# Kernel optimization log

Measured on AMD Instinct MI355X. Metric: run time of the kernel, lower is better.

## Reference

```python
"""Interleaved hybrid decoder trunk: 4 residual layers alternating two causal token mixers.

Layer i uses mixer (i mod 2): even layers run an S5-style complex-diagonal state-space
mixer, odd layers run MoBA-style block-sparse attention with learned block choice.
Each layer is: h <- h + OutProj( Mixer(InProj(RMSNorm(h))) * SiLU(gate) ), where the
single combined input projection yields the mixer's inputs and a SiLU gate path.

Input  x: (BATCH, SEQ, D_MODEL) float32
Output  : (BATCH, SEQ, D_MODEL) float32
"""
import jax, jax.numpy as jnp
from jax import lax
import numpy as np

D_MODEL = 1024
BATCH = 1
SEQ = 16384
DEPTH = 4

N_MIXERS = 2
N_SSM_LAYERS = (DEPTH + 1) // 2
N_ATTN_LAYERS = DEPTH // 2
SSM_WIDTH = D_MODEL
SSM_GROUP = 16
SSM_GROUPS = SSM_WIDTH // SSM_GROUP
SSM_STATE = 64
DT_MIN = 1e-3
DT_MAX = 1e-1
HEAD_DIM = 128
N_HEADS = D_MODEL // HEAD_DIM
ATTN_WIDTH = N_HEADS * HEAD_DIM
ROT_DIM = HEAD_DIM // 4
ROPE_THETA = 500000.0
MOBA_BLOCK = 256
MOBA_TOPK = 3
Q_CHUNK = 128
NORM_EPS = 1e-6


def rms_norm(x, g):
    xf = x.astype(jnp.float32)
    y = xf * lax.rsqrt(jnp.mean(xf * xf, axis=-1, keepdims=True) + NORM_EPS)
    return (y * g.astype(jnp.float32)).astype(x.dtype)


def partial_rotary(x, pos):
    half = ROT_DIM // 2
    inv_freq = ROPE_THETA ** (-(jnp.arange(half, dtype=jnp.float32) * 2.0) / ROT_DIM)
    ang = pos.astype(jnp.float32)[:, None] * inv_freq[None, :]
    cos, sin = jnp.cos(ang), jnp.sin(ang)
    xf = x.astype(jnp.float32)
    x1, x2, rest = xf[..., :half], xf[..., half:ROT_DIM], xf[..., ROT_DIM:]
    out = jnp.concatenate([x1 * cos - x2 * sin, x2 * cos + x1 * sin, rest], axis=-1)
    return out.astype(x.dtype)


def _complex_linear_combine(e1, e2):
    a1r, a1i, b1r, b1i = e1
    a2r, a2i, b2r, b2i = e2
    ar = a2r * a1r - a2i * a1i
    ai = a2r * a1i + a2i * a1r
    br = a2r * b1r - a2i * b1i + b2r
    bi = a2r * b1i + a2i * b1r + b2i
    return (ar, ai, br, bi)


def s5_mixer(h, w_in, a_re, a_im, log_dt, b_re, b_im, c_re, c_im, d_skip, w_glu, b_glu, w_out):
    bsz, seq, _ = h.shape
    proj = h @ w_in
    u, z = proj[..., :SSM_WIDTH], proj[..., SSM_WIDTH:]
    uf = u.astype(jnp.float32)
    ug = uf.reshape(bsz, seq, SSM_GROUPS, SSM_GROUP)
    dt = jnp.exp(log_dt.astype(jnp.float32))[:, None]
    lr, li = a_re.astype(jnp.float32), a_im.astype(jnp.float32)
    mag = jnp.exp(lr * dt)
    ab_re, ab_im = mag * jnp.cos(li * dt), mag * jnp.sin(li * dt)
    den = lr * lr + li * li
    nr, ni = ab_re - 1.0, ab_im
    f_re = (nr * lr + ni * li) / den
    f_im = (ni * lr - nr * li) / den
    bu_re = jnp.einsum('blgc,gpc->blgp', ug, b_re.astype(jnp.float32))
    bu_im = jnp.einsum('blgc,gpc->blgp', ug, b_im.astype(jnp.float32))
    in_re = f_re * bu_re - f_im * bu_im
    in_im = f_re * bu_im + f_im * bu_re
    a_re_t = jnp.broadcast_to(ab_re, in_re.shape)
    a_im_t = jnp.broadcast_to(ab_im, in_re.shape)
    _, _, s_re, s_im = lax.associative_scan(
        _complex_linear_combine, (a_re_t, a_im_t, in_re, in_im), axis=1)
    y = (jnp.einsum('blgp,gcp->blgc', s_re, c_re.astype(jnp.float32))
         - jnp.einsum('blgp,gcp->blgc', s_im, c_im.astype(jnp.float32)))
    y = y.reshape(bsz, seq, SSM_WIDTH) + d_skip.astype(jnp.float32) * uf
    y = jax.nn.gelu(y)
    y = y * jax.nn.sigmoid(y @ w_glu.astype(jnp.float32) + b_glu.astype(jnp.float32))
    y = y.astype(h.dtype) * jax.nn.silu(z)
    return y @ w_out


def moba_mixer(h, w_in, q_gain, k_gain, w_out):
    bsz, seq, _ = h.shape
    proj = h @ w_in
    q, k, v, z = jnp.split(proj, 4, axis=-1)

    def heads(t):
        return t.reshape(bsz, seq, N_HEADS, HEAD_DIM).transpose(0, 2, 1, 3)

    pos = jnp.arange(seq)
    q = partial_rotary(rms_norm(heads(q), q_gain), pos)
    k = partial_rotary(rms_norm(heads(k), k_gain), pos)
    v = heads(v)
    n_blocks = -(-seq // MOBA_BLOCK)
    pad = n_blocks * MOBA_BLOCK - seq
    k_pad = jnp.pad(k, ((0, 0), (0, 0), (0, pad), (0, 0)))
    v_pad = jnp.pad(v, ((0, 0), (0, 0), (0, pad), (0, 0)))
    k_blocks = k_pad.reshape(bsz, N_HEADS, n_blocks, MOBA_BLOCK, HEAD_DIM)
    v_blocks = v_pad.reshape(bsz, N_HEADS, n_blocks, MOBA_BLOCK, HEAD_DIM)
    k_mean = jnp.mean(k_blocks.astype(jnp.float32), axis=3)
    top_k = min(MOBA_TOPK, n_blocks)
    scale = HEAD_DIM ** -0.5
    b_idx = jnp.arange(bsz)[:, None, None, None]
    h_idx = jnp.arange(N_HEADS)[None, :, None, None]
    blk_ids = jnp.arange(n_blocks)
    key_off = jnp.arange(MOBA_BLOCK)

    def chunk(c):
        start = c * Q_CHUNK
        qc = lax.dynamic_slice_in_dim(q, start, Q_CHUNK, axis=2).astype(jnp.float32)
        own = start // MOBA_BLOCK
        q_pos = start + jnp.arange(Q_CHUNK)
        gate = jnp.einsum('bhqd,bhnd->bhqn', qc, k_mean)
        gate = jnp.where(blk_ids[None, None, None, :] < own, gate, -jnp.inf)
        _, sel = lax.top_k(gate, top_k)
        sel_valid = sel < own
        k_sel = k_blocks[b_idx, h_idx, sel].astype(jnp.float32)
        v_sel = v_blocks[b_idx, h_idx, sel].astype(jnp.float32)
        s_sel = jnp.einsum('bhqd,bhqnkd->bhqnk', qc, k_sel) * scale
        s_sel = jnp.where(sel_valid[..., None], s_sel, -jnp.inf)
        k_own = lax.dynamic_slice_in_dim(k_pad, own * MOBA_BLOCK, MOBA_BLOCK, axis=2).astype(jnp.float32)
        v_own = lax.dynamic_slice_in_dim(v_pad, own * MOBA_BLOCK, MOBA_BLOCK, axis=2).astype(jnp.float32)
        s_own = jnp.einsum('bhqd,bhkd->bhqk', qc, k_own) * scale
        causal = (own * MOBA_BLOCK + key_off)[None, :] <= q_pos[:, None]
        s_own = jnp.where(causal, s_own, -jnp.inf)
        logits = jnp.concatenate(
            [s_own, s_sel.reshape(bsz, N_HEADS, Q_CHUNK, top_k * MOBA_BLOCK)], axis=-1)
        p = jax.nn.softmax(logits, axis=-1)
        p_own = p[..., :MOBA_BLOCK]
        p_sel = p[..., MOBA_BLOCK:].reshape(bsz, N_HEADS, Q_CHUNK, top_k, MOBA_BLOCK)
        o = (jnp.einsum('bhqk,bhkd->bhqd', p_own, v_own)
             + jnp.einsum('bhqnk,bhqnkd->bhqd', p_sel, v_sel))
        return o.astype(h.dtype)

    out = lax.map(chunk, jnp.arange(seq // Q_CHUNK))
    out = out.transpose(1, 0, 3, 2, 4).reshape(bsz, seq, ATTN_WIDTH)
    return (out * jax.nn.silu(z)) @ w_out


def setup_inputs(seed: int = 0) -> dict:
    key = jax.random.key(seed)
    ks = jax.random.split(key, 20)
    f32 = jnp.float32
    na, nb = N_SSM_LAYERS, N_ATTN_LAYERS
    G, P, C = SSM_GROUPS, SSM_STATE, SSM_GROUP
    x = jax.random.normal(ks[0], (BATCH, SEQ, D_MODEL), f32)
    norm_g = 1.0 + 0.02 * jax.random.normal(ks[1], (DEPTH, D_MODEL), f32)
    ssm_w_in = jax.random.normal(ks[2], (na, D_MODEL, 2 * SSM_WIDTH), f32) * D_MODEL ** -0.5
    ssm_a_re = -0.5 + 0.01 * jax.random.normal(ks[3], (na, G, P), f32)
    ssm_a_im = (jnp.pi * jnp.arange(P, dtype=f32))[None, None, :] + 0.01 * jax.random.normal(ks[4], (na, G, P), f32)
    ssm_log_dt = jax.random.uniform(ks[5], (na, G), f32, minval=float(np.log(DT_MIN)), maxval=float(np.log(DT_MAX)))
    ssm_b_re = jax.random.normal(ks[6], (na, G, P, C), f32) * (2 * C) ** -0.5
    ssm_b_im = jax.random.normal(ks[7], (na, G, P, C), f32) * (2 * C) ** -0.5
    ssm_c_re = jax.random.normal(ks[8], (na, G, C, P), f32) * P ** -0.5
    ssm_c_im = jax.random.normal(ks[9], (na, G, C, P), f32) * P ** -0.5
    ssm_d = jax.random.normal(ks[10], (na, SSM_WIDTH), f32)
    ssm_w_glu = jax.random.normal(ks[11], (na, SSM_WIDTH, SSM_WIDTH), f32) * SSM_WIDTH ** -0.5
    ssm_b_glu = 0.01 * jax.random.normal(ks[12], (na, SSM_WIDTH), f32)
    ssm_w_out = jax.random.normal(ks[13], (na, SSM_WIDTH, D_MODEL), f32) * SSM_WIDTH ** -0.5
    attn_w_in = jax.random.normal(ks[14], (nb, D_MODEL, 4 * ATTN_WIDTH), f32) * D_MODEL ** -0.5
    attn_q_gain = 1.0 + 0.02 * jax.random.normal(ks[15], (nb, HEAD_DIM), f32)
    attn_k_gain = 1.0 + 0.02 * jax.random.normal(ks[16], (nb, HEAD_DIM), f32)
    attn_w_out = jax.random.normal(ks[17], (nb, ATTN_WIDTH, D_MODEL), f32) * ATTN_WIDTH ** -0.5
    return {"x": x, "norm_g": norm_g, "ssm_w_in": ssm_w_in, "ssm_a_re": ssm_a_re,
            "ssm_a_im": ssm_a_im, "ssm_log_dt": ssm_log_dt, "ssm_b_re": ssm_b_re,
            "ssm_b_im": ssm_b_im, "ssm_c_re": ssm_c_re, "ssm_c_im": ssm_c_im,
            "ssm_d": ssm_d, "ssm_w_glu": ssm_w_glu, "ssm_b_glu": ssm_b_glu,
            "ssm_w_out": ssm_w_out, "attn_w_in": attn_w_in, "attn_q_gain": attn_q_gain,
            "attn_k_gain": attn_k_gain, "attn_w_out": attn_w_out}


def reference(x, norm_g, ssm_w_in, ssm_a_re, ssm_a_im, ssm_log_dt, ssm_b_re, ssm_b_im,
              ssm_c_re, ssm_c_im, ssm_d, ssm_w_glu, ssm_b_glu, ssm_w_out,
              attn_w_in, attn_q_gain, attn_k_gain, attn_w_out):
    h = x
    for i in range(DEPTH):
        hn = rms_norm(h, norm_g[i])
        j = i // N_MIXERS
        if i % N_MIXERS == 0:
            y = s5_mixer(hn, ssm_w_in[j], ssm_a_re[j], ssm_a_im[j], ssm_log_dt[j],
                         ssm_b_re[j], ssm_b_im[j], ssm_c_re[j], ssm_c_im[j], ssm_d[j],
                         ssm_w_glu[j], ssm_b_glu[j], ssm_w_out[j])
        else:
            y = moba_mixer(hn, attn_w_in[j], attn_q_gain[j], attn_k_gain[j], attn_w_out[j])
        h = h + y
    return h
```

## Files before the change

### kernel.hip

```cpp
#include <hip/hip_runtime.h>
#include <hip/hip_cooperative_groups.h>
#include <cstdio>
#include <cstdint>
namespace cg = cooperative_groups;

#define LAS __attribute__((address_space(3)))
typedef unsigned short bf16_t;
typedef short bf16x8 __attribute__((ext_vector_type(8)));
typedef short s16x4 __attribute__((ext_vector_type(4)));
typedef float f32x2 __attribute__((ext_vector_type(2)));
typedef float f32x4 __attribute__((ext_vector_type(4)));
typedef float f32x16 __attribute__((ext_vector_type(16)));
typedef unsigned u32x2 __attribute__((ext_vector_type(2)));
typedef unsigned u32x4 __attribute__((ext_vector_type(4)));
typedef __bf16 bf16v2 __attribute__((ext_vector_type(2)));

__device__ __forceinline__ unsigned pk2(float lo, float hi) { f32x2 v = {lo, hi}; bf16v2 b = __builtin_convertvector(v, bf16v2); return __builtin_bit_cast(unsigned, b); }
__device__ __forceinline__ float bflo(unsigned w) { return __uint_as_float(w << 16); }
__device__ __forceinline__ float bfhi(unsigned w) { return __uint_as_float(w & 0xffff0000u); }
__device__ __forceinline__ float sigmoidf_(float x) { return 1.0f / (1.0f + __expf(-x)); }
__device__ __forceinline__ float gelu_tanh(float y) { const float t = 0.7978845608028654f * (y + 0.044715f * y * y * y); const float e = __expf(2.0f * t); const float th = 1.0f - 2.0f / (e + 1.0f); return 0.5f * y * (1.0f + th); }

__device__ __forceinline__ int tid_l() { int t = threadIdx.x; asm volatile("" : "+v"(t)); return t; }
__device__ __forceinline__ int sg_l(int v) { v = __builtin_amdgcn_readfirstlane(v); asm volatile("" : "+s"(v)); return v; }
constexpr int L = 16384, DM = 1024, NH = 8, HD = 128, NBLK = 64;
constexpr size_t MiB = 1u << 20;
constexpr size_t WS_CTL = 0, WS_BAR = 16 * 1024, WS_KMEAN = 256 * 1024;
constexpr int LDS_BARST = 146432;
constexpr size_t WS_W = 1 * MiB, WS_TAB = 11 * MiB, WS_XN = 21 * MiB, WS_BIG = 53 * MiB;
constexpr size_t WS_U = WS_BIG, WS_Z = WS_BIG + 32 * MiB, WS_YG = WS_BIG + 64 * MiB, WS_Y2 = WS_BIG + 96 * MiB;
constexpr size_t WS_P1 = 181 * MiB, WS_P2 = 213 * MiB, WS_SLOC = 181 * MiB, WS_SIN = 213 * MiB;
constexpr size_t WS_LPART = 245 * MiB, WS_ROPE = 247 * MiB, WS_EP = 249 * MiB, WS_END = 251 * MiB;
constexpr int EP_STRIDE = 19 * 64 * 2;
constexpr int TAB_STRIDE = 147456;
constexpr int LIST_PER_HEAD = 516096;
__host__ __device__ __forceinline__ int list_off(int n) { return 16128 * n - 128 * n * (n - 1); }
constexpr int LDS_BYTES = 147456;
constexpr float NORM_EPS = 1e-6f;

namespace pg8 {
constexpr int BM = 256, BK = 64, HALF = 128, HTB = HALF * BK * 2, STAGE_BYTES = 8 * HTB, NXCD = 8, WGM = 8;
__host__ __device__ __forceinline__ int lds_byte(int r, int c) { const int st = (r >> 4) * 2 + (c >> 5), rr = r & 15, cc = c & 31, ob = rr * 64 + cc * 2; return st * 1024 + (ob ^ (((ob >> 9) & 1) << 5)); }
// ... 4 lines not shown
struct StaticOrder {
    int nM, nN, nwg, G, c;
    __host__ __device__ void init(int M, int N, int G_, int c_) { nM = M / BM; nN = N / BM; nwg = nM * nN; G = G_; c = c_; }
    __host__ __device__ bool next(int i, Unit& u) const {
        const long Lx = (long)i * G + c; if (Lx >= nwg) return false;
        int wgid = (int)Lx; { const int q = nwg / NXCD, r = nwg % NXCD, xcd = wgid % NXCD, off = wgid / NXCD; wgid = (xcd < r ? xcd * (q + 1) : r * (q + 1) + (xcd - r) * q) + off; }
        const int nig = WGM * nN, gid = wgid / nig, fm = gid * WGM, gsz = (nM - fm) < WGM ? (nM - fm) : WGM;
        u.pm = fm + ((wgid % nig) % gsz); u.pn = (wgid % nig) / gsz; return true;
    }
    __device__ __forceinline__ void a_ready(const Unit&) const {}
    __device__ __forceinline__ void done(const Unit&) const {}
};

struct EpiStore {
    static constexpr bool PERM = true, AFTER_DRAIN = false;
    bf16_t* O; int ldc; int split_cols; size_t split_stride;
    __device__ __forceinline__ void operator()(const f32x4 (&acc)[2][2][4][2], const Unit& u, int wr, int wc, int fr, int fq) const {
        const int row0 = u.pm * BM + wr * 64 + fr; int colt = u.pn * BM; bf16_t* base = O;
        if (split_cols) { const int t = colt / split_cols; base += (size_t)t * split_stride; colt -= t * split_cols; }
        const int col0 = colt + wc * 32 + 8 * fq;
#pragma unroll
        for (int ai = 0; ai < 2; ++ai)
#pragma unroll
            for (int m = 0; m < 4; ++m) { bf16_t* rowp = base + (size_t)(row0 + ai * HALF + m * 16) * ldc + col0;
#pragma unroll
                for (int bj = 0; bj < 2; ++bj) { const f32x4 v0 = acc[ai][bj][m][0], v1 = acc[ai][bj][m][1];
                    u32x4 w; w.x = pk2(v0[0], v0[1]); w.y = pk2(v0[2], v0[3]); w.z = pk2(v1[0], v1[1]); w.w = pk2(v1[2], v1[3]);
                    *(u32x4*)(rowp + bj * HALF) = w; } }
    }
};
struct EpiGlu {
    static constexpr bool PERM = true, AFTER_DRAIN = false;
    const bf16_t* YG; const bf16_t* Z; const float* bias; bf16_t* O;
    __device__ __forceinline__ void operator()(const f32x4 (&acc)[2][2][4][2], const Unit& u, int wr, int wc, int fr, int fq) const {
        const int row0 = u.pm * BM + wr * 64 + fr; const int col0 = u.pn * BM + wc * 32 + 8 * fq;
#pragma unroll
        for (int bj = 0; bj < 2; ++bj) {
            const f32x4 b0 = *(const f32x4*)(bias + col0 + bj * HALF), b1 = *(const f32x4*)(bias + col0 + bj * HALF + 4);
#pragma unroll
            for (int ai = 0; ai < 2; ++ai)
#pragma unroll
// ... 4 lines not shown
                    float r[8];
#pragma unroll
                    for (int q = 0; q < 4; ++q) {
                        const float a0 = q < 2 ? v0[2 * q] : v1[2 * q - 4], a1 = q < 2 ? v0[2 * q + 1] : v1[2 * q - 3];
                        const float y0 = bflo(yv[q]), y1 = bfhi(yv[q]), z0 = bflo(zv[q]), z1 = bfhi(zv[q]);
                        r[2 * q] = y0 * sigmoidf_(a0) * (z0 * sigmoidf_(z0)); r[2 * q + 1] = y1 * sigmoidf_(a1) * (z1 * sigmoidf_(z1));
                    }
                    u32x4 w; w.x = pk2(r[0], r[1]); w.y = pk2(r[2], r[3]); w.z = pk2(r[4], r[5]); w.w = pk2(r[6], r[7]);
                    *(u32x4*)(O + off) = w;
                }
        }
    }
};
struct EpiRes {
    static constexpr bool PERM = true, AFTER_DRAIN = false;
    const float* base; float* out;
    __device__ __forceinline__ void operator()(const f32x4 (&acc)[2][2][4][2], const Unit& u, int wr, int wc, int fr, int fq) const {
        const int row0 = u.pm * BM + wr * 64 + fr; const int col0 = u.pn * BM + wc * 32 + 8 * fq;
#pragma unroll
        for (int ai = 0; ai < 2; ++ai)
#pragma unroll
            for (int m = 0; m < 4; ++m)
#pragma unroll
                for (int bj = 0; bj < 2; ++bj) {
                    const size_t off = (size_t)(row0 + ai * HALF + m * 16) * DM + col0 + bj * HALF;
                    const f32x4 a0 = *(const f32x4*)(base + off), a1 = *(const f32x4*)(base + off + 4);
                    *(f32x4*)(out + off) = a0 + acc[ai][bj][m][0]; *(f32x4*)(out + off + 4) = a1 + acc[ai][bj][m][1];
                }
    }
};

template <class Epi, class Sched, bool ALIGN_EPI = false, bool SP2 = false>
__device__ __forceinline__ void gemm_phase(LAS unsigned char* lds, const Gemm g, const Sched& S, const Epi& E) {
    const int tid = tid_l(), wid = __builtin_amdgcn_readfirstlane(tid >> 6), lane = tid & 63, wr = wid >> 2, wc = wid & 3, fr = lane & 15, fq = lane >> 4;
    const int K = g.K, nt = K / BK;
    unsigned voffA[2], voffB[2];
#pragma unroll
    for (int i = 0; i < 2; ++i) { int R, C; stage_rc(tid * 16 + i * 8192, R, C); const int Rb = Epi::PERM ? ((R & ~31) + perm32(R & 31)) : R;
        voffA[i] = (unsigned)(R * K + C) * 2u; voffB[i] = (unsigned)(Rb * K + C) * 2u; }
    const size_t kstep = (size_t)(BK * 2);
    const size_t hstep = (size_t)HALF * K * 2;
    const size_t tstep = 2 * hstep;
    const unsigned ldsw = (unsigned)wid * 1024u;
// ... 106 lines not shown

struct Args { const float* in[18]; float* out; unsigned char* ws; };
typedef const __attribute__((address_space(4))) Args* ArgsP;
__device__ __forceinline__ ArgsP launder(ArgsP p) { asm volatile("" : "+s"(p)); return p; }

#define MFMA16(a, b, c) __builtin_amdgcn_mfma_f32_16x16x32_bf16((a), (b), (c), 0, 0, 0)
#define MFMA32(a, b, c) __builtin_amdgcn_mfma_f32_32x32x16_bf16((a), (b), (c), 0, 0, 0)

__device__ __forceinline__ float wave_sum(float v) {
#pragma unroll
    for (int o = 1; o < 64; o <<= 1) v += __shfl_xor(v, o);
    return v;
}

__device__ __forceinline__ int head_perm(int x) { const int pos = x & 127; return (x & ~127) + (pos & 3) * 32 + (pos >> 2); }
template <int MODE>
__device__ __forceinline__ void transpose_item(const float* W, int K, int N, bf16_t* WT, float* scr, int item, int lane) {
    const int nblk = N / 32, kb = item / nblk, nb = item % nblk, k0 = 64 * kb, n0 = 32 * nb;
#pragma unroll 8
    for (int i = 0; i < 32; ++i) { const int kk = 2 * i + (lane >> 5); int sk = k0 + kk, sn = n0 + (lane & 31);
        if (MODE == 1 && sn >= 3072) sn = head_perm(sn);
        if (MODE == 2) sk = head_perm(sk);
        scr[kk * 33 + (lane & 31)] = W[(size_t)sk * N + sn]; }
    __builtin_amdgcn_wave_barrier(); asm volatile("s_waitcnt lgkmcnt(0)" ::: "memory");
    const int c = lane & 7;
#pragma unroll
    for (int j = 0; j < 4; ++j) { const int n = (lane >> 3) + 8 * j; const float* s = scr + (8 * c) * 33 + n;
        u32x4 o; o.x = pk2(s[0 * 33], s[1 * 33]); o.y = pk2(s[2 * 33], s[3 * 33]); o.z = pk2(s[4 * 33], s[5 * 33]); o.w = pk2(s[6 * 33], s[7 * 33]);
        *(u32x4*)(WT + (size_t)(n0 + n) * K + k0 + 8 * c) = o; }
    asm volatile("s_waitcnt lgkmcnt(0)" ::: "memory"); __builtin_amdgcn_wave_barrier();
}

__device__ __forceinline__ void ssm_tables(ArgsP a, int j, int g, unsigned char* smem, unsigned char* tab) {
    float* Epow = (float*)smem;
    float* Bb = Epow + 17 * 64 * 2;
    float* Cc = Bb + 64 * 16 * 2;
    float* Fp = Cc + 16 * 64 * 2;
    float* Km = Fp + 128;
// ... 69 lines not shown
        if (n == 18) { const double nr = cr - 1.0, ni = ci, den = lr * lr + li * li; cr = (nr * lr + ni * li) / den; ci = (ni * lr - nr * li) / den; }
        epb[(size_t)jg * EP_STRIDE + (n * 64 + p) * 2] = (float)cr; epb[(size_t)jg * EP_STRIDE + (n * 64 + p) * 2 + 1] = (float)ci;
    }
}
__device__ __forceinline__ void prep_phase(ArgsP a, int layer, const float* h, unsigned char* smem) {
    const int tid = tid_l(), lane = tid & 63, wave = tid >> 6, G = sg_l(gridDim.x), bid = sg_l(blockIdx.x);
    unsigned char* ws = a->ws;
    const int j = layer >> 1;
    if ((layer & 1) == 0) {
        for (int g = bid; g < 64; g += G) ssm_tables(a, j, g, smem, ws + WS_TAB + (size_t)g * TAB_STRIDE);
    }
    __syncthreads();
    float* scr = (float*)(smem + wave * 16384);
    const int gw = bid * 8 + wave, NGW = G * 8;
    bf16_t* Wb = (bf16_t*)(ws + WS_W);
    if ((layer & 1) == 0) {
        const float* w_in = a->in[2] + (size_t)j * 1024 * 2048; const float* w_glu = a->in[11] + (size_t)j * 1024 * 1024; const float* w_out = a->in[13] + (size_t)j * 1024 * 1024;
        for (int it = gw; it < 2048; it += NGW) {
            if (it < 1024) transpose_item<0>(w_in, 1024, 2048, Wb, scr, it, lane);
            else if (it < 1536) transpose_item<0>(w_glu, 1024, 1024, Wb + 2048 * 1024, scr, it - 1024, lane);
            else transpose_item<0>(w_out, 1024, 1024, Wb + 3072 * 1024, scr, it - 1536, lane);
        }
    } else {
        const float* w_in = a->in[14] + (size_t)j * 1024 * 4096; const float* w_out = a->in[17] + (size_t)j * 1024 * 1024;
        for (int it = gw; it < 2560; it += NGW) {
            if (it < 2048) transpose_item<1>(w_in, 1024, 4096, Wb, scr, it, lane);
            else transpose_item<2>(w_out, 1024, 1024, Wb + 4096 * 1024, scr, it - 2048, lane);
        }
    }
    const float* gain = a->in[1] + layer * 1024;
    bf16_t* XN = (bf16_t*)(ws + WS_XN);
    f32x4 gv[4];
#pragma unroll
    for (int q = 0; q < 4; ++q) gv[q] = *(const f32x4*)(gain + 4 * lane + 256 * q);
    for (int m = gw; m < L; m += NGW) {
        const f32x4* xr = (const f32x4*)(h + (size_t)m * DM) + lane;
        f32x4 v[4]; float s = 0.f;
#pragma unroll
        for (int q = 0; q < 4; ++q) { v[q] = xr[64 * q]; s += (v[q].x * v[q].x + v[q].y * v[q].y) + (v[q].z * v[q].z + v[q].w * v[q].w); }
        const float rstd = rsqrtf(wave_sum(s) * (1.f / DM) + NORM_EPS);
        u32x2* o8 = (u32x2*)(XN + (size_t)m * DM) + lane;
#pragma unroll
        for (int q = 0; q < 4; ++q) { u32x2 w; w.x = pk2(v[q].x * rstd * gv[q].x, v[q].y * rstd * gv[q].y); w.y = pk2(v[q].z * rstd * gv[q].z, v[q].w * rstd * gv[q].w); o8[64 * q] = w; }
    }
}

__device__ __forceinline__ void ssm_s1(ArgsP a, unsigned char* smem) {
    const int tid = tid_l(), lane = tid & 63, wave = tid >> 6, G = sg_l(gridDim.x);
    unsigned char* ws = a->ws;
    const bf16_t* U = (const bf16_t*)(ws + WS_U); float* SL = (float*)(ws + WS_SLOC);
    for (int unit = sg_l(blockIdx.x); unit < 256; unit += G) {
        const int g = unit >> 2, qtr = unit & 3;
        __syncthreads();
        { const u32x4* src = (const u32x4*)(ws + WS_TAB + (size_t)g * TAB_STRIDE + 16384); u32x4* dst = (u32x4*)smem;
          for (int e = tid; e < 4096; e += 512) dst[e] = src[e]; }
        __syncthreads();
#pragma unroll 1
        for (int nt = 0; nt < 2; ++nt) {
            const int chunk0 = qtr * 256 + wave * 32 + nt * 16, n = lane & 15;
            bf16x8 B[8];
#pragma unroll
            for (int ks = 0; ks < 8; ++ks) B[ks] = *(const bf16x8*)(U + (size_t)((chunk0 + n) * 16 + ks * 2 + (lane >> 5)) * DM + g * 16 + ((lane >> 4) & 1) * 8);
#pragma unroll
            for (int mt = 0; mt < 8; ++mt) {
                f32x4 acc = {0.f, 0.f, 0.f, 0.f};
// ... 73 lines not shown
                *(u32x2*)(YG + off) = w;
                asm volatile("" ::: "memory");
            }
        }
    }
}

constexpr int QK_STRIDE = 4096;
constexpr int KL_STRIDE = 272, VL_STRIDE = 520, VT_OFF = 256 * KL_STRIDE;

__device__ __forceinline__ void attn_a1(ArgsP a, int j, unsigned char* smem, int dry) {
    const int tid = tid_l(), G = sg_l(gridDim.x);
    unsigned char* ws = a->ws;
    bf16_t* QKVZ = (bf16_t*)(ws + WS_BIG); const float* rope = (const float*)(ws + WS_ROPE); float* kmean = (float*)(ws + WS_KMEAN);
    if (sg_l(blockIdx.x) == 0) ((unsigned*)(ws + WS_CTL))[tid] = 0u;
    const int seg = tid & 15, rg = tid >> 4;
    const float* qg = a->in[15] + j * 128 + seg * 8; const float* kg = a->in[16] + j * 128 + seg * 8;
    float gq[8], gk[8];
#pragma unroll
    for (int i = 0; i < 8; ++i) { gq[i] = qg[i]; gk[i] = kg[i]; }
    float* red = (float*)(smem + 72 * 1024);
    for (int unit = sg_l(blockIdx.x); unit < 512; unit += G) {
        const int h = unit & 7, b = unit >> 3;
        float ksum[8];
#pragma unroll
        for (int i = 0; i < 8; ++i) ksum[i] = 0.f;
        __syncthreads();
        for (int ps = 0; ps < 8; ++ps) {
            const int t = b * 256 + ps * 32 + rg;
            float cs[8], sn[8];
            if (seg < 4) {
#pragma unroll
                for (int i = 0; i < 8; ++i) { const f32x2 r = *(const f32x2*)(rope + ((size_t)t * 16 + (seg & 1) * 8 + i) * 2); cs[i] = r.x; sn[i] = r.y; }
            }
#pragma unroll
            for (int which = 0; which < 2; ++which) {
                bf16_t* p = QKVZ + (size_t)t * QK_STRIDE + which * 1024 + h * 128 + seg * 8;
                const u32x4 raw = *(const u32x4*)p;
                float x[8];
#pragma unroll
                for (int q = 0; q < 4; ++q) { x[2 * q] = bflo(raw[q]); x[2 * q + 1] = bfhi(raw[q]); }
                float ss = 0.f;
#pragma unroll
                for (int i = 0; i < 8; ++i) ss += x[i] * x[i];
                ss += __shfl_xor(ss, 1); ss += __shfl_xor(ss, 2); ss += __shfl_xor(ss, 4); ss += __shfl_xor(ss, 8);
                const float rstd = rsqrtf(ss * (1.f / 128.f) + NORM_EPS);
#pragma unroll
                for (int i = 0; i < 8; ++i) x[i] = x[i] * rstd * (which == 0 ? gq[i] : gk[i]);
                float y[8];
#pragma unroll
                for (int i = 0; i < 8; ++i) {
                    const float o = __shfl_xor(x[i], 2);
                    y[i] = x[i];
                    if (seg < 2) y[i] = x[i] * cs[i] - o * sn[i];
                    else if (seg < 4) y[i] = x[i] * cs[i] + o * sn[i];
                }
                u32x4 w; w.x = pk2(y[0], y[1]); w.y = pk2(y[2], y[3]); w.z = pk2(y[4], y[5]); w.w = pk2(y[6], y[7]);
                if (!dry) *(u32x4*)p = w;
                if (which == 1) {
#pragma unroll
                    for (int i = 0; i < 8; ++i) ksum[i] += y[i];
                }
            }
            { const int key = ps * 32 + rg; const u32x4 raw = *(const u32x4*)(QKVZ + (size_t)t * QK_STRIDE + 2048 + h * 128 + seg * 8);
              *(u32x4*)(smem + key * KL_STRIDE + seg * 16) = raw; }
        }
#pragma unroll
        for (int i = 0; i < 8; ++i) red[rg * 128 + seg * 8 + i] = ksum[i];
        __syncthreads();
        if (tid < 128) { float s = 0.f;
#pragma unroll
            for (int r = 0; r < 32; ++r) s += red[r * 128 + tid];
            if (!dry) kmean[((size_t)h * 64 + b) * 128 + tid] = s * (1.f / 256.f); }
        for (int e = tid; e < 4096; e += 512) {
            const int d = e & 127, ko = e >> 7, key0 = ko * 8;
            unsigned short v[8];
#pragma unroll
            for (int i = 0; i < 8; ++i) v[i] = *(const unsigned short*)(smem + (key0 + i) * KL_STRIDE + d * 2);
            u32x4 w; w.x = v[0] | ((unsigned)v[1] << 16); w.y = v[2] | ((unsigned)v[3] << 16); w.z = v[4] | ((unsigned)v[5] << 16); w.w = v[6] | ((unsigned)v[7] << 16);
            if (!dry) *(u32x4*)(QKVZ + (size_t)(b * 256 + 2 * d + (key0 >> 7)) * QK_STRIDE + 2048 + h * 128 + (key0 & 127)) = w;
        }
    }
}

__device__ __forceinline__ bool gate_better(float v, int i, float w, int k) { return v > w || (v == w && i < k); }
#define TOP3_INSERT(s_, n_) do { const float _s = (s_); const int _n = (n_); \
    const bool _b1 = gate_better(_s, _n, v1, i1), _b2 = gate_better(_s, _n, v2, i2), _b3 = gate_better(_s, _n, v3, i3); \
    const float _nv3 = _b2 ? v2 : (_b3 ? _s : v3); const int _ni3 = _b2 ? i2 : (_b3 ? _n : i3); \
    const float _nv2 = _b1 ? v1 : (_b2 ? _s : v2); const int _ni2 = _b1 ? i1 : (_b2 ? _n : i2); \
    const float _nv1 = _b1 ? _s : v1; const int _ni1 = _b1 ? _n : i1; \
    v1 = _nv1; i1 = _ni1; v2 = _nv2; i2 = _ni2; v3 = _nv3; i3 = _ni3; } while (0)
__device__ __forceinline__ void attn_a2(ArgsP a, unsigned char* smem, int dry) {
    const int tid = tid_l(), lane = tid & 63, wave = tid >> 6, G = sg_l(gridDim.x), r = lane & 31, hh = lane >> 5;
// ... 280 lines not shown
#define PH(b) ((PH_MASK >> (b)) & 1)
#ifndef REP_MASK
#define REP_MASK 0
#endif
#ifndef XSYNC
#define XSYNC 0
#endif
#define REP(b) for (int _r = 0; _r < 1 + ((REP_MASK >> (b)) & 1); ++_r)
__global__ void __launch_bounds__(512, 2) hybrid_fwd(Args a_unused) {
    extern __shared__ __attribute__((aligned(16))) unsigned char smem[];
    cg::grid_group grid = cg::this_grid();
    LAS unsigned char* lds = (LAS unsigned char*)smem;
    const ArgsP ap = (ArgsP)__builtin_amdgcn_kernarg_segment_ptr();
    if (threadIdx.x < 2) ((volatile LAS unsigned*)(lds + LDS_BARST))[threadIdx.x] = 0u;
    __syncthreads();
    const XcdBarrier xbar = xcd_barrier_post((unsigned*)(ap->ws + WS_BAR), (volatile LAS unsigned*)(lds + LDS_BARST));

#define a launder(ap)
#define ws (launder(ap)->ws)
#define Wb ((bf16_t*)(ws + WS_W))
#define XN ((bf16_t*)(ws + WS_XN))
    REP(0) if (PH(0)) pre0_phase(a);
    grid.sync();
    for (int _x = 0; _x < XSYNC; ++_x) xcd_barrier(xbar);
    REP(0) if (PH(0)) prep_phase(a, 0, a->in[0], smem);
    xcd_barrier(xbar);
#pragma unroll 1
    for (int layer = 0; layer < 4; ++layer) {
        const int j = layer >> 1;
        if ((layer & 1) == 0) {
            REP(1) if (PH(1)) { pg8::Gemm g{XN, Wb, L, 2048, 1024}; pg8::StaticOrder S; S.init(L, 2048, sg_l(gridDim.x), sg_l(blockIdx.x));
              pg8::EpiStore E{(bf16_t*)(ws + WS_U), 1024, 1024, (size_t)(WS_Z - WS_U) / 2};
              pg8::gemm_phase<pg8::EpiStore, pg8::StaticOrder, true, true>(lds, g, S, E); }
            xcd_barrier(xbar);
            REP(2) if (PH(2)) ssm_s1(a, smem);
            xcd_barrier(xbar);
            REP(3) if (PH(3)) ssm_s2(a, j, smem);
            xcd_barrier(xbar);
            REP(4) if (PH(4)) ssm_s3(a, j, smem);
            xcd_barrier(xbar);
            REP(5) if (PH(5)) { pg8::Gemm g{(const bf16_t*)(ws + WS_YG), Wb + 2048 * 1024, L, 1024, 1024}; pg8::StaticOrder S; S.init(L, 1024, sg_l(gridDim.x), sg_l(blockIdx.x));
              pg8::EpiGlu E{(const bf16_t*)(ws + WS_YG), (const bf16_t*)(ws + WS_Z), a->in[12] + j * 1024, (bf16_t*)(ws + WS_Y2)};
              pg8::gemm_phase<pg8::EpiGlu, pg8::StaticOrder, true, true>(lds, g, S, E); }
            xcd_barrier(xbar);
            REP(6) if (PH(6)) { pg8::Gemm g{(const bf16_t*)(ws + WS_Y2), Wb + 3072 * 1024, L, 1024, 1024}; pg8::StaticOrder S; S.init(L, 1024, sg_l(gridDim.x), sg_l(blockIdx.x));
              pg8::EpiRes E{layer == 0 ? a->in[0] : (const float*)a->out, a->out};
              pg8::gemm_phase<pg8::EpiRes, pg8::StaticOrder, true, true>(lds, g, S, E); }
            xcd_barrier(xbar);
        } else {
            REP(7) if (PH(7)) { pg8::Gemm g{XN, Wb, L, 4096, 1024}; pg8::StaticOrder S; S.init(L, 4096, sg_l(gridDim.x), sg_l(blockIdx.x));
              pg8::EpiStore E{(bf16_t*)(ws + WS_BIG), 4096, 0, 0};
              pg8::gemm_phase<pg8::EpiStore, pg8::StaticOrder, true, true>(lds, g, S, E); }
            xcd_barrier(xbar);
            REP(8) if (PH(8)) attn_a1(a, j, smem, sg_l(_r == 0 && ((REP_MASK >> 8) & 1)));
            xcd_barrier(xbar);
            REP(9) if (PH(9)) attn_a2(a, smem, sg_l(_r == 0 && ((REP_MASK >> 9) & 1)));
            xcd_barrier(xbar);
            REP(10) if (PH(10)) attn_a3(a, j, smem);
            xcd_barrier(xbar);
            REP(11) if (PH(11)) attn_a4(a, j, smem, sg_l(_r == 0 && ((REP_MASK >> 11) & 1)));
            xcd_barrier(xbar);
            REP(12) if (PH(12)) { pg8::Gemm g{XN, Wb + 4096 * 1024, L, 1024, 1024}; pg8::StaticOrder S; S.init(L, 1024, sg_l(gridDim.x), sg_l(blockIdx.x));
              pg8::EpiRes E{layer == 0 ? a->in[0] : (const float*)a->out, a->out};
              pg8::gemm_phase<pg8::EpiRes, pg8::StaticOrder, true, true>(lds, g, S, E); }
            xcd_barrier(xbar);
        }
        if (layer < 3) { REP(13) if (PH(13)) prep_phase(a, layer + 1, a->out, smem); xcd_barrier(xbar); }
    }
}

#undef a
#undef ws
#undef Wb
#undef XN
extern "C" void kernel_launch(void* const* d_in, const int* in_sizes, int n_in, void* d_out, int out_size, void* d_ws, size_t ws_size, hipStream_t stream) {
    static int grid = 0;
    if (grid == 0) {
        if (n_in != 18 || out_size != L * DM || ws_size < WS_END) { fprintf(stderr, "kernel_launch: unexpected shapes (n_in %d, out %d, ws %zu)\n", n_in, out_size, ws_size); grid = -1; return; }
        int dev = 0, cus = 0, per_cu = 0;
        hipGetDevice(&dev); hipDeviceGetAttribute(&cus, hipDeviceAttributeMultiprocessorCount, dev);
        hipFuncSetAttribute((const void*)hybrid_fwd, hipFuncAttributeMaxDynamicSharedMemorySize, LDS_BYTES);
        hipOccupancyMaxActiveBlocksPerMultiprocessor(&per_cu, (const void*)hybrid_fwd, 512, LDS_BYTES);
        if (per_cu < 1) { fprintf(stderr, "kernel_launch: occupancy query says %d blocks per CU\n", per_cu); per_cu = 1; }
        grid = cus * 1;
        if (grid > 256) grid = 256;
    }
    if (grid < 0) return;
    Args a{};
    for (int i = 0; i < 18; ++i) a.in[i] = (const float*)d_in[i];
    a.out = (float*)d_out; a.ws = (unsigned char*)d_ws;
    hipMemsetAsync((char*)d_ws + WS_BAR, 0, 16 * 1024, stream);
    void* args[] = {&a};
    hipError_t e = hipLaunchCooperativeKernel((const void*)hybrid_fwd, dim3(grid), dim3(512), args, LDS_BYTES, stream);
    if (e != hipSuccess) fprintf(stderr, "cooperative launch failed: %s (grid %d)\n", hipGetErrorString(e), grid);
}
```

Measured before the change: 1.796 ms.

## Fuse RMSNorm into GEMM epilogues, fold gain into weights, restructure attention prep

```diff
diff --git a/kernel.hip b/kernel.hip
--- a/kernel.hip
+++ b/kernel.hip
@@ -25,7 +25,7 @@
 __device__ __forceinline__ int sg_l(int v) { v = __builtin_amdgcn_readfirstlane(v); asm volatile("" : "+s"(v)); return v; }
 constexpr int L = 16384, DM = 1024, NH = 8, HD = 128, NBLK = 64;
 constexpr size_t MiB = 1u << 20;
-constexpr size_t WS_CTL = 0, WS_BAR = 16 * 1024, WS_KMEAN = 256 * 1024;
+constexpr size_t WS_CTL = 0, WS_BAR = 16 * 1024, WS_KMEAN = 256 * 1024, WS_ROWSQ = 512 * 1024;
 constexpr int LDS_BARST = 146432;
 constexpr size_t WS_W = 1 * MiB, WS_TAB = 11 * MiB, WS_XN = 21 * MiB, WS_BIG = 53 * MiB;
 constexpr size_t WS_U = WS_BIG, WS_Z = WS_BIG + 32 * MiB, WS_YG = WS_BIG + 64 * MiB, WS_Y2 = WS_BIG + 96 * MiB;
@@ -60,7 +60,7 @@
 
 struct EpiStore {
     static constexpr bool PERM = true, AFTER_DRAIN = false;
-    bf16_t* O; int ldc; int split_cols; size_t split_stride;
+    bf16_t* O; int ldc; int split_cols; size_t split_stride; const float* rowsq;
     __device__ __forceinline__ void operator()(const f32x4 (&acc)[2][2][4][2], const Unit& u, int wr, int wc, int fr, int fq) const {
         const int row0 = u.pm * BM + wr * 64 + fr; int colt = u.pn * BM; bf16_t* base = O;
         if (split_cols) { const int t = colt / split_cols; base += (size_t)t * split_stride; colt -= t * split_cols; }
@@ -69,8 +69,9 @@
         for (int ai = 0; ai < 2; ++ai)
 #pragma unroll
             for (int m = 0; m < 4; ++m) { bf16_t* rowp = base + (size_t)(row0 + ai * HALF + m * 16) * ldc + col0;
-#pragma unroll
-                for (int bj = 0; bj < 2; ++bj) { const f32x4 v0 = acc[ai][bj][m][0], v1 = acc[ai][bj][m][1];
+                const float rs = rsqrtf(rowsq[row0 + ai * HALF + m * 16] * (1.f / 1024.f) + NORM_EPS);
+#pragma unroll
+                for (int bj = 0; bj < 2; ++bj) { const f32x4 v0 = acc[ai][bj][m][0] * rs, v1 = acc[ai][bj][m][1] * rs;
                     u32x4 w; w.x = pk2(v0[0], v0[1]); w.y = pk2(v0[2], v0[3]); w.z = pk2(v1[0], v1[1]); w.w = pk2(v1[2], v1[3]);
                     *(u32x4*)(rowp + bj * HALF) = w; } }
     }
@@ -105,19 +106,27 @@
 };
 struct EpiRes {
     static constexpr bool PERM = true, AFTER_DRAIN = false;
-    const float* base; float* out;
+    const float* base; float* out; bf16_t* xn; float* rowsq;
     __device__ __forceinline__ void operator()(const f32x4 (&acc)[2][2][4][2], const Unit& u, int wr, int wc, int fr, int fq) const {
         const int row0 = u.pm * BM + wr * 64 + fr; const int col0 = u.pn * BM + wc * 32 + 8 * fq;
 #pragma unroll
         for (int ai = 0; ai < 2; ++ai)
 #pragma unroll
-            for (int m = 0; m < 4; ++m)
+            for (int m = 0; m < 4; ++m) {
+                float ss = 0.f;
 #pragma unroll
                 for (int bj = 0; bj < 2; ++bj) {
                     const size_t off = (size_t)(row0 + ai * HALF + m * 16) * DM + col0 + bj * HALF;
-                    const f32x4 a0 = *(const f32x4*)(base + off), a1 = *(const f32x4*)(base + off + 4);
-                    *(f32x4*)(out + off) = a0 + acc[ai][bj][m][0]; *(f32x4*)(out + off + 4) = a1 + acc[ai][bj][m][1];
+                    const f32x4 v0 = *(const f32x4*)(base + off) + acc[ai][bj][m][0], v1 = *(const f32x4*)(base + off + 4) + acc[ai][bj][m][1];
+                    *(f32x4*)(out + off) = v0; *(f32x4*)(out + off + 4) = v1;
+                    if (xn) {
+                        u32x4 w; w.x = pk2(v0[0], v0[1]); w.y = pk2(v0[2], v0[3]); w.z = pk2(v1[0], v1[1]); w.w = pk2(v1[2], v1[3]);
+                        *(u32x4*)(xn + off) = w;
+                        ss += (v0[0] * v0[0] + v0[1] * v0[1]) + (v0[2] * v0[2] + v0[3] * v0[3]) + (v1[0] * v1[0] + v1[1] * v1[1]) + (v1[2] * v1[2] + v1[3] * v1[3]);
+                    }
                 }
+                if (xn) { ss += __shfl_xor(ss, 16); ss += __shfl_xor(ss, 32); if (fq == 0) atomicAdd(rowsq + row0 + ai * HALF + m * 16, ss); }
+            }
     }
 };
 
@@ -254,14 +263,14 @@
 }
 
 __device__ __forceinline__ int head_perm(int x) { const int pos = x & 127; return (x & ~127) + (pos & 3) * 32 + (pos >> 2); }
-template <int MODE>
-__device__ __forceinline__ void transpose_item(const float* W, int K, int N, bf16_t* WT, float* scr, int item, int lane) {
+template <int MODE, bool GAIN>
+__device__ __forceinline__ void transpose_item(const float* W, int K, int N, bf16_t* WT, float* scr, int item, int lane, const float* gain = nullptr) {
     const int nblk = N / 32, kb = item / nblk, nb = item % nblk, k0 = 64 * kb, n0 = 32 * nb;
 #pragma unroll 8
     for (int i = 0; i < 32; ++i) { const int kk = 2 * i + (lane >> 5); int sk = k0 + kk, sn = n0 + (lane & 31);
         if (MODE == 1 && sn >= 3072) sn = head_perm(sn);
         if (MODE == 2) sk = head_perm(sk);
-        scr[kk * 33 + (lane & 31)] = W[(size_t)sk * N + sn]; }
+        scr[kk * 33 + (lane & 31)] = W[(size_t)sk * N + sn] * (GAIN ? gain[sk] : 1.f); }
     __builtin_amdgcn_wave_barrier(); asm volatile("s_waitcnt lgkmcnt(0)" ::: "memory");
     const int c = lane & 7;
 #pragma unroll
@@ -361,34 +370,34 @@
     float* scr = (float*)(smem + wave * 16384);
     const int gw = bid * 8 + wave, NGW = G * 8;
     bf16_t* Wb = (bf16_t*)(ws + WS_W);
+    const float* gain = a->in[1] + layer * 1024;
     if ((layer & 1) == 0) {
         const float* w_in = a->in[2] + (size_t)j * 1024 * 2048; const float* w_glu = a->in[11] + (size_t)j * 1024 * 1024; const float* w_out = a->in[13] + (size_t)j * 1024 * 1024;
         for (int it = gw; it < 2048; it += NGW) {
-            if (it < 1024) transpose_item<0>(w_in, 1024, 2048, Wb, scr, it, lane);
-            else if (it < 1536) transpose_item<0>(w_glu, 1024, 1024, Wb + 2048 * 1024, scr, it - 1024, lane);
-            else transpose_item<0>(w_out, 1024, 1024, Wb + 3072 * 1024, scr, it - 1536, lane);
+            if (it < 1024) transpose_item<0, true>(w_in, 1024, 2048, Wb, scr, it, lane, gain);
+            else if (it < 1536) transpose_item<0, false>(w_glu, 1024, 1024, Wb + 2048 * 1024, scr, it - 1024, lane);
+            else transpose_item<0, false>(w_out, 1024, 1024, Wb + 3072 * 1024, scr, it - 1536, lane);
         }
     } else {
         const float* w_in = a->in[14] + (size_t)j * 1024 * 4096; const float* w_out = a->in[17] + (size_t)j * 1024 * 1024;
         for (int it = gw; it < 2560; it += NGW) {
-            if (it < 2048) transpose_item<1>(w_in, 1024, 4096, Wb, scr, it, lane);
-            else transpose_item<2>(w_out, 1024, 1024, Wb + 4096 * 1024, scr, it - 2048, lane);
-        }
-    }
-    const float* gain = a->in[1] + layer * 1024;
-    bf16_t* XN = (bf16_t*)(ws + WS_XN);
-    f32x4 gv[4];
-#pragma unroll
-    for (int q = 0; q < 4; ++q) gv[q] = *(const f32x4*)(gain + 4 * lane + 256 * q);
-    for (int m = gw; m < L; m += NGW) {
-        const f32x4* xr = (const f32x4*)(h + (size_t)m * DM) + lane;
-        f32x4 v[4]; float s = 0.f;
-#pragma unroll
-        for (int q = 0; q < 4; ++q) { v[q] = xr[64 * q]; s += (v[q].x * v[q].x + v[q].y * v[q].y) + (v[q].z * v[q].z + v[q].w * v[q].w); }
-        const float rstd = rsqrtf(wave_sum(s) * (1.f / DM) + NORM_EPS);
-        u32x2* o8 = (u32x2*)(XN + (size_t)m * DM) + lane;
-#pragma unroll
-        for (int q = 0; q < 4; ++q) { u32x2 w; w.x = pk2(v[q].x * rstd * gv[q].x, v[q].y * rstd * gv[q].y); w.y = pk2(v[q].z * rstd * gv[q].z, v[q].w * rstd * gv[q].w); o8[64 * q] = w; }
+            if (it < 2048) transpose_item<1, true>(w_in, 1024, 4096, Wb, scr, it, lane, gain);
+            else transpose_item<2, false>(w_out, 1024, 1024, Wb + 4096 * 1024, scr, it - 2048, lane);
+        }
+    }
+    if (layer == 0) {
+        bf16_t* XN = (bf16_t*)(ws + WS_XN); float* rowsq = (float*)(ws + WS_ROWSQ);
+        for (int m = gw; m < L; m += NGW) {
+            const f32x4* xr = (const f32x4*)(h + (size_t)m * DM) + lane;
+            f32x4 v[4]; float s = 0.f;
+#pragma unroll
+            for (int q = 0; q < 4; ++q) { v[q] = xr[64 * q]; s += (v[q].x * v[q].x + v[q].y * v[q].y) + (v[q].z * v[q].z + v[q].w * v[q].w); }
+            s = wave_sum(s);
+            if (lane == 0) rowsq[m] = s;
+            u32x2* o8 = (u32x2*)(XN + (size_t)m * DM) + lane;
+#pragma unroll
+            for (int q = 0; q < 4; ++q) { u32x2 w; w.x = pk2(v[q].x, v[q].y); w.y = pk2(v[q].z, v[q].w); o8[64 * q] = w; }
+        }
     }
 }
 
@@ -396,6 +405,7 @@
     const int tid = tid_l(), lane = tid & 63, wave = tid >> 6, G = sg_l(gridDim.x);
     unsigned char* ws = a->ws;
     const bf16_t* U = (const bf16_t*)(ws + WS_U); float* SL = (float*)(ws + WS_SLOC);
+    { float* rowsq = (float*)(ws + WS_ROWSQ); for (int e = sg_l(blockIdx.x) * 512 + tid; e < L; e += G * 512) rowsq[e] = 0.f; }
     for (int unit = sg_l(blockIdx.x); unit < 256; unit += G) {
         const int g = unit >> 2, qtr = unit & 3;
         __syncthreads();
@@ -499,6 +509,7 @@
     unsigned char* ws = a->ws;
     bf16_t* QKVZ = (bf16_t*)(ws + WS_BIG); const float* rope = (const float*)(ws + WS_ROPE); float* kmean = (float*)(ws + WS_KMEAN);
     if (sg_l(blockIdx.x) == 0) ((unsigned*)(ws + WS_CTL))[tid] = 0u;
+    if (!dry) { float* rowsq = (float*)(ws + WS_ROWSQ); for (int e = sg_l(blockIdx.x) * 512 + tid; e < L; e += G * 512) rowsq[e] = 0.f; }
     const int seg = tid & 15, rg = tid >> 4;
     const float* qg = a->in[15] + j * 128 + seg * 8; const float* kg = a->in[16] + j * 128 + seg * 8;
     float gq[8], gk[8];
@@ -511,44 +522,51 @@
 #pragma unroll
         for (int i = 0; i < 8; ++i) ksum[i] = 0.f;
         __syncthreads();
-        for (int ps = 0; ps < 8; ++ps) {
-            const int t = b * 256 + ps * 32 + rg;
-            float cs[8], sn[8];
-            if (seg < 4) {
-#pragma unroll
-                for (int i = 0; i < 8; ++i) { const f32x2 r = *(const f32x2*)(rope + ((size_t)t * 16 + (seg & 1) * 8 + i) * 2); cs[i] = r.x; sn[i] = r.y; }
+#pragma unroll 1
+        for (int pb = 0; pb < 2; ++pb) {
+            u32x4 rq[4], rk[4], rv[4]; f32x2 rp[4][8];
+#pragma unroll
+            for (int p4 = 0; p4 < 4; ++p4) {
+                const int t = b * 256 + (pb * 4 + p4) * 32 + rg;
+                const bf16_t* p = QKVZ + (size_t)t * QK_STRIDE + h * 128 + seg * 8;
+                rq[p4] = *(const u32x4*)p; rk[p4] = *(const u32x4*)(p + 1024); rv[p4] = *(const u32x4*)(p + 2048);
+#pragma unroll
+                for (int i = 0; i < 8; ++i) rp[p4][i] = *(const f32x2*)(rope + ((size_t)t * 16 + (seg & 1) * 8 + i) * 2);
             }
 #pragma unroll
-            for (int which = 0; which < 2; ++which) {
-                bf16_t* p = QKVZ + (size_t)t * QK_STRIDE + which * 1024 + h * 128 + seg * 8;
-                const u32x4 raw = *(const u32x4*)p;
-                float x[8];
-#pragma unroll
-                for (int q = 0; q < 4; ++q) { x[2 * q] = bflo(raw[q]); x[2 * q + 1] = bfhi(raw[q]); }
-                float ss = 0.f;
-#pragma unroll
-                for (int i = 0; i < 8; ++i) ss += x[i] * x[i];
-                ss += __shfl_xor(ss, 1); ss += __shfl_xor(ss, 2); ss += __shfl_xor(ss, 4); ss += __shfl_xor(ss, 8);
-                const float rstd = rsqrtf(ss * (1.f / 128.f) + NORM_EPS);
-#pragma unroll
-                for (int i = 0; i < 8; ++i) x[i] = x[i] * rstd * (which == 0 ? gq[i] : gk[i]);
-                float y[8];
-#pragma unroll
-                for (int i = 0; i < 8; ++i) {
-                    const float o = __shfl_xor(x[i], 2);
-                    y[i] = x[i];
-                    if (seg < 2) y[i] = x[i] * cs[i] - o * sn[i];
-                    else if (seg < 4) y[i] = x[i] * cs[i] + o * sn[i];
+            for (int p4 = 0; p4 < 4; ++p4) {
+                const int ps = pb * 4 + p4, t = b * 256 + ps * 32 + rg;
+#pragma unroll
+                for (int which = 0; which < 2; ++which) {
+                    bf16_t* p = QKVZ + (size_t)t * QK_STRIDE + which * 1024 + h * 128 + seg * 8;
+                    const u32x4 raw = which == 0 ? rq[p4] : rk[p4];
+                    float x[8];
+#pragma unroll
+                    for (int q = 0; q < 4; ++q) { x[2 * q] = bflo(raw[q]); x[2 * q + 1] = bfhi(raw[q]); }
+                    float ss = 0.f;
+#pragma unroll
+                    for (int i = 0; i < 8; ++i) ss += x[i] * x[i];
+                    ss += __shfl_xor(ss, 1); ss += __shfl_xor(ss, 2); ss += __shfl_xor(ss, 4); ss += __shfl_xor(ss, 8);
+                    const float rstd = rsqrtf(ss * (1.f / 128.f) + NORM_EPS);
+#pragma unroll
+                    for (int i = 0; i < 8; ++i) x[i] = x[i] * rstd * (which == 0 ? gq[i] : gk[i]);
+                    float y[8];
+#pragma unroll
+                    for (int i = 0; i < 8; ++i) {
+                        const float o = __shfl_xor(x[i], 2);
+                        y[i] = x[i];
+                        if (seg < 2) y[i] = x[i] * rp[p4][i].x - o * rp[p4][i].y;
+                        else if (seg < 4) y[i] = x[i] * rp[p4][i].x + o * rp[p4][i].y;
+                    }
+                    u32x4 w; w.x = pk2(y[0], y[1]); w.y = pk2(y[2], y[3]); w.z = pk2(y[4], y[5]); w.w = pk2(y[6], y[7]);
+                    if (!dry) *(u32x4*)p = w;
+                    if (which == 1) {
+#pragma unroll
+                        for (int i = 0; i < 8; ++i) ksum[i] += y[i];
+                    }
                 }
-                u32x4 w; w.x = pk2(y[0], y[1]); w.y = pk2(y[2], y[3]); w.z = pk2(y[4], y[5]); w.w = pk2(y[6], y[7]);
-                if (!dry) *(u32x4*)p = w;
-                if (which == 1) {
-#pragma unroll
-                    for (int i = 0; i < 8; ++i) ksum[i] += y[i];
-                }
+                { const int key = ps * 32 + rg; *(u32x4*)(smem + key * 256 + ((seg ^ ((key >> 3) & 15)) * 16)) = rv[p4]; }
             }
-            { const int key = ps * 32 + rg; const u32x4 raw = *(const u32x4*)(QKVZ + (size_t)t * QK_STRIDE + 2048 + h * 128 + seg * 8);
-              *(u32x4*)(smem + key * KL_STRIDE + seg * 16) = raw; }
         }
 #pragma unroll
         for (int i = 0; i < 8; ++i) red[rg * 128 + seg * 8 + i] = ksum[i];
@@ -558,10 +576,10 @@
             for (int r = 0; r < 32; ++r) s += red[r * 128 + tid];
             if (!dry) kmean[((size_t)h * 64 + b) * 128 + tid] = s * (1.f / 256.f); }
         for (int e = tid; e < 4096; e += 512) {
-            const int d = e & 127, ko = e >> 7, key0 = ko * 8;
+            const int ko = e & 31, d = e >> 5, key0 = ko * 8;
             unsigned short v[8];
 #pragma unroll
-            for (int i = 0; i < 8; ++i) v[i] = *(const unsigned short*)(smem + (key0 + i) * KL_STRIDE + d * 2);
+            for (int i = 0; i < 8; ++i) v[i] = *(const unsigned short*)(smem + (key0 + i) * 256 + (((d >> 3) ^ (ko & 15)) * 16) + (d & 7) * 2);
             u32x4 w; w.x = v[0] | ((unsigned)v[1] << 16); w.y = v[2] | ((unsigned)v[3] << 16); w.z = v[4] | ((unsigned)v[5] << 16); w.w = v[6] | ((unsigned)v[7] << 16);
             if (!dry) *(u32x4*)(QKVZ + (size_t)(b * 256 + 2 * d + (key0 >> 7)) * QK_STRIDE + 2048 + h * 128 + (key0 & 127)) = w;
         }
@@ -872,7 +890,7 @@
     const ArgsP ap = (ArgsP)__builtin_amdgcn_kernarg_segment_ptr();
     if (threadIdx.x < 2) ((volatile LAS unsigned*)(lds + LDS_BARST))[threadIdx.x] = 0u;
     __syncthreads();
-    const XcdBarrier xbar = xcd_barrier_post((unsigned*)(ap->ws + WS_BAR), (volatile LAS unsigned*)(lds + LDS_BARST));
+    if (blockIdx.x == 0) for (int e = threadIdx.x; e < XCD_BAR_WORDS; e += 512) ((unsigned*)(ap->ws + WS_BAR))[e] = 0u;
 
 #define a launder(ap)
 #define ws (launder(ap)->ws)
@@ -880,6 +898,7 @@
 #define XN ((bf16_t*)(ws + WS_XN))
     REP(0) if (PH(0)) pre0_phase(a);
     grid.sync();
+    const XcdBarrier xbar = xcd_barrier_post((unsigned*)(ws + WS_BAR), (volatile LAS unsigned*)(lds + LDS_BARST));
     for (int _x = 0; _x < XSYNC; ++_x) xcd_barrier(xbar);
     REP(0) if (PH(0)) prep_phase(a, 0, a->in[0], smem);
     xcd_barrier(xbar);
@@ -887,8 +906,8 @@
     for (int layer = 0; layer < 4; ++layer) {
         const int j = layer >> 1;
         if ((layer & 1) == 0) {
-            REP(1) if (PH(1)) { pg8::Gemm g{XN, Wb, L, 2048, 1024}; pg8::StaticOrder S; S.init(L, 2048, sg_l(gridDim.x), sg_l(blockIdx.x));
-              pg8::EpiStore E{(bf16_t*)(ws + WS_U), 1024, 1024, (size_t)(WS_Z - WS_U) / 2};
+            REP(1) if (PH(1)) { pg8::Gemm g{layer == 0 ? XN : (bf16_t*)(ws + WS_Y2), Wb, L, 2048, 1024}; pg8::StaticOrder S; S.init(L, 2048, sg_l(gridDim.x), sg_l(blockIdx.x));
+              pg8::EpiStore E{(bf16_t*)(ws + WS_U), 1024, 1024, (size_t)(WS_Z - WS_U) / 2, (const float*)(ws + WS_ROWSQ)};
               pg8::gemm_phase<pg8::EpiStore, pg8::StaticOrder, true, true>(lds, g, S, E); }
             xcd_barrier(xbar);
             REP(2) if (PH(2)) ssm_s1(a, smem);
@@ -902,12 +921,12 @@
               pg8::gemm_phase<pg8::EpiGlu, pg8::StaticOrder, true, true>(lds, g, S, E); }
             xcd_barrier(xbar);
             REP(6) if (PH(6)) { pg8::Gemm g{(const bf16_t*)(ws + WS_Y2), Wb + 3072 * 1024, L, 1024, 1024}; pg8::StaticOrder S; S.init(L, 1024, sg_l(gridDim.x), sg_l(blockIdx.x));
-              pg8::EpiRes E{layer == 0 ? a->in[0] : (const float*)a->out, a->out};
+              pg8::EpiRes E{layer == 0 ? a->in[0] : (const float*)a->out, a->out, layer < 3 ? XN : (bf16_t*)nullptr, (float*)(ws + WS_ROWSQ)};
               pg8::gemm_phase<pg8::EpiRes, pg8::StaticOrder, true, true>(lds, g, S, E); }
             xcd_barrier(xbar);
         } else {
             REP(7) if (PH(7)) { pg8::Gemm g{XN, Wb, L, 4096, 1024}; pg8::StaticOrder S; S.init(L, 4096, sg_l(gridDim.x), sg_l(blockIdx.x));
-              pg8::EpiStore E{(bf16_t*)(ws + WS_BIG), 4096, 0, 0};
+              pg8::EpiStore E{(bf16_t*)(ws + WS_BIG), 4096, 0, 0, (const float*)(ws + WS_ROWSQ)};
               pg8::gemm_phase<pg8::EpiStore, pg8::StaticOrder, true, true>(lds, g, S, E); }
             xcd_barrier(xbar);
             REP(8) if (PH(8)) attn_a1(a, j, smem, sg_l(_r == 0 && ((REP_MASK >> 8) & 1)));
@@ -919,7 +938,7 @@
             REP(11) if (PH(11)) attn_a4(a, j, smem, sg_l(_r == 0 && ((REP_MASK >> 11) & 1)));
             xcd_barrier(xbar);
             REP(12) if (PH(12)) { pg8::Gemm g{XN, Wb + 4096 * 1024, L, 1024, 1024}; pg8::StaticOrder S; S.init(L, 1024, sg_l(gridDim.x), sg_l(blockIdx.x));
-              pg8::EpiRes E{layer == 0 ? a->in[0] : (const float*)a->out, a->out};
+              pg8::EpiRes E{(const float*)a->out, a->out, layer < 3 ? (bf16_t*)(ws + WS_Y2) : (bf16_t*)nullptr, (float*)(ws + WS_ROWSQ)};
               pg8::gemm_phase<pg8::EpiRes, pg8::StaticOrder, true, true>(lds, g, S, E); }
             xcd_barrier(xbar);
         }
@@ -936,9 +955,9 @@
     if (grid == 0) {
         if (n_in != 18 || out_size != L * DM || ws_size < WS_END) { fprintf(stderr, "kernel_launch: unexpected shapes (n_in %d, out %d, ws %zu)\n", n_in, out_size, ws_size); grid = -1; return; }
         int dev = 0, cus = 0, per_cu = 0;
-        hipGetDevice(&dev); hipDeviceGetAttribute(&cus, hipDeviceAttributeMultiprocessorCount, dev);
-        hipFuncSetAttribute((const void*)hybrid_fwd, hipFuncAttributeMaxDynamicSharedMemorySize, LDS_BYTES);
-        hipOccupancyMaxActiveBlocksPerMultiprocessor(&per_cu, (const void*)hybrid_fwd, 512, LDS_BYTES);
+        (void)hipGetDevice(&dev); (void)hipDeviceGetAttribute(&cus, hipDeviceAttributeMultiprocessorCount, dev);
+        (void)hipFuncSetAttribute((const void*)hybrid_fwd, hipFuncAttributeMaxDynamicSharedMemorySize, LDS_BYTES);
+        (void)hipOccupancyMaxActiveBlocksPerMultiprocessor(&per_cu, (const void*)hybrid_fwd, 512, LDS_BYTES);
         if (per_cu < 1) { fprintf(stderr, "kernel_launch: occupancy query says %d blocks per CU\n", per_cu); per_cu = 1; }
         grid = cus * 1;
         if (grid > 256) grid = 256;
@@ -947,7 +966,6 @@
     Args a{};
     for (int i = 0; i < 18; ++i) a.in[i] = (const float*)d_in[i];
     a.out = (float*)d_out; a.ws = (unsigned char*)d_ws;
-    hipMemsetAsync((char*)d_ws + WS_BAR, 0, 16 * 1024, stream);
     void* args[] = {&a};
     hipError_t e = hipLaunchCooperativeKernel((const void*)hybrid_fwd, dim3(grid), dim3(512), args, LDS_BYTES, stream);
     if (e != hipSuccess) fprintf(stderr, "cooperative launch failed: %s (grid %d)\n", hipGetErrorString(e), grid);
```

Result: faster. 1.730 ms (-3.7%).
